# Optimization experiments

Hardware: AMD Instinct MI355X
Metric: run time of the kernel (lower is better)

## Reference

```python
import math
import jax
import jax.numpy as jnp
from jax import lax
import numpy as np

D_MODEL = 1024
BATCH = 8
SEQ = 2048
DEPTH = 2

GRID_W = 64
CTX_LEN = 256
N_BRANCH = 4
D_BRANCH = D_MODEL // N_BRANCH
S5_GROUP = 16
S5_GROUPS = D_BRANCH // S5_GROUP
S5_STATE = 64
HG_HEAD = 64
HG_HEADS = D_BRANCH // HG_HEAD
HG_CHUNK = 16
RET_HEAD = 64
RET_HEADS = D_BRANCH // RET_HEAD
RET_CHUNK = 64
ROPE_BASE = 10000.0
RW_HEAD = 64
RW_HEADS = D_BRANCH // RW_HEAD
RW_LORA = 16
RW_SHIFT_W = 3 * D_BRANCH + 4 * RW_LORA
LN_EPS = 1e-5
RMS_EPS = 1e-6
RW_GN_EPS = 64e-5
DEEPNORM_ALPHA = (2 * DEPTH) ** 0.25
DEEPNORM_BETA = (8 * DEPTH) ** -0.25
IN_WIDTHS = (D_BRANCH, D_BRANCH,
             D_BRANCH, 2 * D_BRANCH, D_BRANCH, D_BRANCH,
             D_BRANCH, D_BRANCH, D_BRANCH, D_BRANCH,
             RW_SHIFT_W, D_BRANCH,
             N_BRANCH * D_MODEL)
D_IN = sum(IN_WIDTHS)


def layer_norm(x):
    xf = x.astype(jnp.float32)
    mu = xf.mean(-1, keepdims=True)
    var = jnp.square(xf - mu).mean(-1, keepdims=True)
    return ((xf - mu) * lax.rsqrt(var + LN_EPS)).astype(x.dtype)


def rms_norm(x):
    xf = x.astype(jnp.float32)
    return xf * lax.rsqrt(jnp.square(xf).mean(-1, keepdims=True) + RMS_EPS)


def split_heads(a, head_dim):
    return a.reshape(*a.shape[:-1], a.shape[-1] // head_dim, head_dim)


def to_dirs(a):
    return jnp.stack([a, jnp.flip(a, axis=1)])


def flip_bwd(a):
    return jnp.stack([a[0], jnp.flip(a[1], axis=1)])


def from_dirs(a):
    return a[0] + jnp.flip(a[1], axis=1)


def _rope_half(x, pos):
    n = x.shape[-1] // 2
    freqs = ROPE_BASE ** (-jnp.arange(n, dtype=jnp.float32) / n)
    ang = pos.astype(jnp.float32)[:, None] * freqs
    cos = jnp.cos(ang)[:, None, :]
    sin = jnp.sin(ang)[:, None, :]
    x1, x2 = x[..., :n], x[..., n:]
    return jnp.concatenate([x1 * cos - x2 * sin, x1 * sin + x2 * cos], axis=-1)


def rotary_2d(x, rows, cols):
    half = x.shape[-1] // 2
    return jnp.concatenate([_rope_half(x[..., :half], rows), _rope_half(x[..., half:], cols)], axis=-1).astype(x.dtype)


def token_shift_centred(x, mu):
    x_prev = jnp.pad(x[:, :-1], ((0, 0), (1, 0), (0, 0)))
    x_next = jnp.pad(x[:, 1:], ((0, 0), (0, 1), (0, 0)))
    return x + mu[0] * (x_prev - x) + mu[1] * (x_next - x)


def _linear_combine(e1, e2):
    a1, b1 = e1
    a2, b2 = e2
    return a1 * a2, a2 * b1 + b2


def s5_mixer(u, lam_re, lam_im, log_dt, b_re, b_im, c_re, c_im, d_skip, h0):
    bsz, t_len, _ = u.shape
    f32 = jnp.float32
    lam = lax.complex(lam_re.astype(f32), lam_im.astype(f32))
    a_bar = jnp.exp(lam * jnp.exp(log_dt.astype(f32))[..., None])
    b_bar = ((a_bar - 1.0) / lam)[..., None] * lax.complex(b_re.astype(f32), b_im.astype(f32))
    ug = to_dirs(u.astype(f32).reshape(bsz, t_len, S5_GROUPS, S5_GROUP)).astype(jnp.complex64)
    bu = jnp.einsum('dgnp,dbtgp->dbtgn', b_bar, ug)
    bu = bu.at[:, :, 0].add(a_bar[:, None] * h0)
    a_seq = jnp.broadcast_to(a_bar[:, None, None], bu.shape)
    _, h = lax.associative_scan(_linear_combine, (a_seq, bu), axis=2)
    c_mat = lax.complex(c_re.astype(f32), c_im.astype(f32))
    y = jnp.einsum('gpn,btgn->btgp', c_mat, from_dirs(h)).real.reshape(bsz, t_len, D_BRANCH)
    return y + d_skip.astype(f32) * u.astype(f32), h[:, :, -1]


def chunk_state_scan(s0, decay, u):
    def step(s, inp):
        dec, uu = inp
        return dec * s + uu, s
    s_last, starts = lax.scan(step, s0, (jnp.moveaxis(decay, 2, 0), jnp.moveaxis(u, 2, 0)))
    return jnp.moveaxis(starts, 0, 2), s_last


def gla_chunkwise(q, k, v, log_f, s0, chunk):
    nd, bsz, t_len, n_h, _ = q.shape
    n = t_len // chunk
    rs = lambda a: a.reshape(nd, bsz, n, chunk, *a.shape[3:])
    q, k, v, log_f = rs(q), rs(k), rs(v), rs(log_f)
    b = jnp.cumsum(log_f, axis=3)
    causal = jnp.tril(jnp.ones((chunk, chunk), dtype=bool))
    diff = b[:, :, :, :, None] - b[:, :, :, None]
    decay = jnp.exp(jnp.where(causal[:, :, None, None], diff, -jnp.inf))
    attn = jnp.einsum('dbntshk,dbnthk,dbnshk->dbntsh', decay, q, k)
    o = jnp.einsum('dbntsh,dbnshv->dbnthv', attn, v)
    b_last = b[:, :, :, -1]
    u = jnp.einsum('dbnshk,dbnshv->dbnhkv', k * jnp.exp(b_last[:, :, :, None] - b), v)
    starts, s_last = chunk_state_scan(s0, jnp.exp(b_last)[..., None], u)
    o = o + jnp.einsum('dbnthk,dbnhkv->dbnthv', q * jnp.exp(b), starts)
    return o.reshape(nd, bsz, t_len, n_h, v.shape[-1]), s_last


def retention_chunkwise(q, k, v, log_gamma, s0):
    nd, bsz, t_len, n_h, _ = q.shape
    L = RET_CHUNK
    n = t_len // L
    rs = lambda a: a.reshape(nd, bsz, n, L, *a.shape[3:])
    q, k, v = rs(q), rs(k), rs(v)
    pos = jnp.arange(L, dtype=jnp.float32)
    rel = pos[:, None] - pos[None, :]
    dmat = jnp.exp(jnp.where((rel >= 0)[None, :, :, None], rel[None, :, :, None] * log_gamma[:, None, None, :], -jnp.inf))
    attn = jnp.einsum('dbnthk,dbnshk->dbntsh', q, k) * dmat[:, None, None]
    o = jnp.einsum('dbntsh,dbnshv->dbnthv', attn, v)
    q_dec = jnp.exp((pos + 1.0)[None, :, None] * log_gamma[:, None, :])
    k_dec = jnp.exp((L - 1.0 - pos)[None, :, None] * log_gamma[:, None, :])
    u = jnp.einsum('dbnshk,dsh,dbnshv->dbnhkv', k, k_dec, v)
    chunk_dec = jnp.broadcast_to(jnp.exp(L * log_gamma)[:, None, None, :, None, None], (nd, 1, n, n_h, 1, 1))
    starts, s_last = chunk_state_scan(s0, chunk_dec, u)
    o = o + jnp.einsum('dbnthk,dth,dbnhkv->dbnthv', q, q_dec, starts)
    return o.reshape(nd, bsz, t_len, n_h, v.shape[-1]), s_last


def _rwkv7_step(s, inp):
    r, w, k, v, kk, a = inp
    sa = jnp.einsum('dbhvk,dbhk->dbhv', s, -kk)
    s = s * w[..., None, :] + sa[..., None] * (kk * a)[..., None, :] + v[..., None] * k[..., None, :]
    return s, jnp.einsum('dbhvk,dbhk->dbhv', s, r)


def rwkv7_mixer(xs, w0, w2, a0, a2, k_k, k_a, r_k, gn_w, gn_b, s0):
    bsz, t_len, _ = xs.shape
    f32 = jnp.float32
    r, k, v, w_lo, a_lo = jnp.split(xs.astype(f32), [D_BRANCH, 2 * D_BRANCH, 3 * D_BRANCH, 3 * D_BRANCH + 2 * RW_LORA], axis=-1)
    w_lo = w_lo.reshape(bsz, t_len, 2, RW_LORA)
    a_lo = a_lo.reshape(bsz, t_len, 2, RW_LORA)
    lw = -jax.nn.softplus(-(w0[:, None, None] + jnp.einsum('btdr,drc->dbtc', jnp.tanh(w_lo), w2))) - 0.5
    decay = jnp.exp(-jnp.exp(lw))
    iclr = jax.nn.sigmoid(a0[:, None, None] + jnp.einsum('btdr,drc->dbtc', a_lo, a2))
    kk = split_heads(k * k_k, RW_HEAD)
    kk = kk / jnp.maximum(jnp.linalg.norm(kk, axis=-1, keepdims=True), 1e-12)
    k_dir = k[None] * (1.0 + (iclr - 1.0) * k_a)
    hs = lambda a: split_heads(a, RW_HEAD)
    seq = (to_dirs(hs(r)), flip_bwd(hs(decay)), flip_bwd(hs(k_dir)), to_dirs(hs(v)), to_dirs(kk), flip_bwd(hs(iclr)))
    s_last, o = lax.scan(_rwkv7_step, s0, tuple(jnp.moveaxis(a, 2, 0) for a in seq))
    o = from_dirs(jnp.moveaxis(o, 0, 2))
    mu = o.mean(-1, keepdims=True)
    var = jnp.square(o - mu).mean(-1, keepdims=True)
    o = ((o - mu) * lax.rsqrt(var + RW_GN_EPS)).reshape(bsz, t_len, D_BRANCH) * gn_w + gn_b
    bonus = (hs(r[None] * k_dir * r_k).sum(-1, keepdims=True) * hs(v)[None]).sum(0)
    return o + bonus.reshape(bsz, t_len, D_BRANCH), s_last


def zero_states(bsz):
    f32 = jnp.float32
    return (jnp.zeros((2, bsz, S5_GROUPS, S5_STATE), jnp.complex64),
            jnp.zeros((2, bsz, HG_HEADS, HG_HEAD, HG_HEAD), f32),
            jnp.zeros((2, bsz, RET_HEADS, RET_HEAD, RET_HEAD), f32),
            jnp.zeros((2, bsz, RW_HEADS, RW_HEAD, RW_HEAD), f32))


def mixer_layer(h, mod, states, grid, lp):
    f32 = jnp.float32
    bsz, t_len, _ = h.shape
    shift, scale, gate = jnp.split(mod, 3, axis=-1)
    u = layer_norm(h) * (1.0 + scale) + shift
    proj = u @ lp['w_in'] + lp['b_in']
    (s5_u, s5_z, hg_q, hg_f, hg_i, hg_z, rt_q, rt_k, rt_v, rt_z, rw_x, rw_z, gate_logits) = jnp.split(
        proj, np.cumsum(IN_WIDTHS)[:-1].tolist(), axis=-1)
    s5_h0, hg_s0, rt_s0, rw_s0 = states

    y, s5_h = s5_mixer(s5_u, lp['s5_lam_re'], lp['s5_lam_im'], lp['s5_log_dt'], lp['s5_b_re'], lp['s5_b_im'],
                       lp['s5_c_re'], lp['s5_c_im'], lp['s5_d'], s5_h0)
    y = jax.nn.gelu(y)
    y_a = y * jax.nn.sigmoid(y @ lp['s5_glu_w'] + lp['s5_glu_b']) * jax.nn.silu(s5_z)

    lb = lp['hg_lb'][:, None, None]
    fgate = lb + (1.0 - lb) * jax.nn.sigmoid(jnp.moveaxis(hg_f.astype(f32).reshape(bsz, t_len, 2, D_BRANCH), 2, 0))
    hh = lambda a: split_heads(a, HG_HEAD)
    o, hg_s = gla_chunkwise(to_dirs(hh(jax.nn.silu(hg_q))), flip_bwd(hh(1.0 - fgate)), to_dirs(hh(hg_i)),
                            flip_bwd(hh(jnp.log(fgate))), hg_s0, HG_CHUNK)
    y_b = rms_norm(from_dirs(o)).reshape(bsz, t_len, D_BRANCH) * lp['hg_norm_w'] * jax.nn.silu(hg_z)

    q = split_heads(rt_q, RET_HEAD)
    k = split_heads(rt_k, RET_HEAD) * RET_HEAD ** -0.5
    if grid is not None:
        q = rotary_2d(q, grid[0], grid[1])
        k = rotary_2d(k, grid[0], grid[1])
    log_gamma = -jnp.exp(lp['ret_decay'].astype(f32))
    o, rt_s = retention_chunkwise(to_dirs(q), to_dirs(k), to_dirs(split_heads(rt_v, RET_HEAD)), log_gamma, rt_s0)
    y_c = rms_norm(from_dirs(o)).reshape(bsz, t_len, D_BRANCH) * jax.nn.silu(rt_z)

    y_d, rw_s = rwkv7_mixer(token_shift_centred(rw_x, lp['rw_mu']), lp['rw_w0'], lp['rw_w2'], lp['rw_a0'],
                            lp['rw_a2'], lp['rw_kk'], lp['rw_ka'], lp['rw_rk'], lp['rw_gn_w'], lp['rw_gn_b'], rw_s0)
    y_d = y_d * jax.nn.silu(rw_z)

# ... rest of the reference not shown
```

## Files before the change

kernel.hip:

```cpp
#include <hip/hip_runtime.h>
#include <hip/hip_bf16.h>
#include <hip/hip_cooperative_groups.h>
#include <cstdio>
namespace cg = cooperative_groups;

typedef __attribute__((ext_vector_type(8))) short bf16x8;
typedef __attribute__((ext_vector_type(4))) float f32x4;
typedef unsigned short u16;

#define D_ 1024
#define NBATCH 8
#define TT 2304
#define MROWS 18432
#define PC 3904
#define DIN 8000
#define C_S5U 0
#define C_S5Z 256
#define C_HGQ 512
#define C_HGF 768
#define C_HGI 1280
#define C_HGZ 1536
#define C_RTQ 1792
#define C_RTK 2048
#define C_RTV 2304
#define C_RTZ 2560
#define C_RWX 2816
#define C_RWZ 3648

#define OFF_WINT   0ul
#define OFF_WBT    (OFF_WINT + 16384000ul)
#define OFF_WOT    (OFF_WBT + 2097152ul)
#define OFF_GLUT   (OFF_WOT + 2097152ul)
#define OFF_U      (OFF_GLUT + 131072ul)
#define OFF_PROJ   (OFF_U + 37748736ul)
#define OFF_HCTX   (OFF_PROJ + 143917056ul)
#define OFF_SCR    (OFF_HCTX + 8388608ul)
#define OFF_RWO    (OFF_SCR)
#define OFF_HGST   (OFF_SCR + 18874368ul)
#define OFF_RTST   (OFF_HGST + 9437184ul)
#define OFF_RETOF  (OFF_SCR + 37748736ul)
#define OFF_S5ST   (OFF_RETOF + 9437184ul)
#define OFF_MODS   (OFF_S5ST + 4718592ul)
#define OFF_HGP    (OFF_MODS + 221184ul)
#define OFF_BONUS  (OFF_HGP + 147456ul)
#define OFF_ROPE   (OFF_BONUS + 589824ul)
#define WS_NEED    (OFF_ROPE + 8192ul)

struct Params {
  const float* in[36];
  float* out;
  char* ws;
};

__device__ __forceinline__ int tid_() { int t = __builtin_amdgcn_workitem_id_x(); asm volatile("" : "+v"(t)); return t; }
__device__ __forceinline__ u16 f2bf(float f) {
  unsigned u = __float_as_uint(f);
  u += 0x7fffu + ((u >> 16) & 1u);
  return (u16)(u >> 16);
}
__device__ __forceinline__ float bf2f(u16 h) { return __uint_as_float(((unsigned)h) << 16); }
__device__ __forceinline__ unsigned pack2(float a, float b) { return (unsigned)f2bf(a) | ((unsigned)f2bf(b) << 16); }
__device__ __forceinline__ float sigmoidf_(float x) { return __builtin_amdgcn_rcpf(1.f + __expf(-x)); }
__device__ __forceinline__ float siluf_(float x) { return x * __builtin_amdgcn_rcpf(1.f + __expf(-x)); }
__device__ __forceinline__ float geluf_(float x) {
  float t = tanhf(0.7978845608028654f * (x + 0.044715f * x * x * x));
  return 0.5f * x * (1.f + t);
}
template <int CTRL>
__device__ __forceinline__ float dppf(float x) {
// ... 131 lines not shown
      *(float4*)(src + i * 256 + lane * 4) = make_float4(v[i*4], v[i*4+1], v[i*4+2], v[i*4+3]);
    }
    if (layer == 1) return;
  }
  int ml = mode == 0 ? 0 : 1;
  float s = 0.f;
#pragma unroll
  for (int i = 0; i < 16; i++) s += v[i];
  float mean = wavesum(s) * (1.f / 1024.f);
  float q2 = 0.f;
#pragma unroll
  for (int i = 0; i < 16; i++) { v[i] -= mean; q2 += v[i] * v[i]; }
  float rstd = rsqrtf(wavesum(q2) * (1.f / 1024.f) + 1e-5f);
  const float* md = (const float*)(p.ws + OFF_MODS) + ((size_t)ml * 9 + modrow_of(row)) * 3072;
  u16* up = (u16*)(p.ws + OFF_U) + (size_t)row * 1024;
#pragma unroll
  for (int i = 0; i < 4; i++) {
    float4 sh = *(const float4*)(md + i * 256 + lane * 4), sc = *(const float4*)(md + 1024 + i * 256 + lane * 4);
    st4bf(up + i * 256 + lane * 4, v[i*4] * rstd * (1.f + sc.x) + sh.x, v[i*4+1] * rstd * (1.f + sc.y) + sh.y,
          v[i*4+2] * rstd * (1.f + sc.z) + sh.z, v[i*4+3] * rstd * (1.f + sc.w) + sh.w);
  }
}

template <int MT, int NT>
__device__ __forceinline__ void gemm_kloop(f32x4 (&acc)[MT][NT], const u16* __restrict__ A, int lda,
                                           const u16* __restrict__ B, int ldb, int K, u16* lds) {
  static_assert(MT == 4, "MT");
  constexpr int BM = MT * 32;
  const int t = tid_(), lane = t & 63, w = t >> 6, wm = w >> 1, wn = w & 1;
  u16* As = lds; u16* Bs = lds + BM * 72;
  const int lr = t >> 3, lc = (t & 7) * 8;
  const unsigned oa = (unsigned)(lr * lda + lc), ob = (unsigned)(lr * ldb + lc);
  const unsigned sa = 32u * (unsigned)lda, sb = 32u * (unsigned)ldb;
  u16* Asw = As + lr * 72 + lc; u16* Bsw = Bs + lr * 72 + lc;
  uint4 ra0, ra1, ra2, ra3, rb0, rb1, rb2, rb3;
  ra0 = *(const uint4*)(A + oa); ra1 = *(const uint4*)(A + (oa + sa)); ra2 = *(const uint4*)(A + (oa + 2 * sa)); ra3 = *(const uint4*)(A + (oa + 3 * sa));
  rb0 = *(const uint4*)(B + ob); rb1 = *(const uint4*)(B + (ob + sb));
  if (NT == 4) { rb2 = *(const uint4*)(B + (ob + 2 * sb)); rb3 = *(const uint4*)(B + (ob + 3 * sb)); }
#pragma unroll 1
  for (int k0 = 0; k0 < K; k0 += 64) {
    __syncthreads();
    *(uint4*)(Asw) = ra0; *(uint4*)(Asw + 32 * 72) = ra1; *(uint4*)(Asw + 64 * 72) = ra2; *(uint4*)(Asw + 96 * 72) = ra3;
    *(uint4*)(Bsw) = rb0; *(uint4*)(Bsw + 32 * 72) = rb1;
    if (NT == 4) { *(uint4*)(Bsw + 64 * 72) = rb2; *(uint4*)(Bsw + 96 * 72) = rb3; }
    __syncthreads();
    {
      const unsigned kn = (k0 + 64 < K) ? k0 + 64 : k0;
      ra0 = *(const uint4*)(A + (oa + kn)); ra1 = *(const uint4*)(A + (oa + sa + kn)); ra2 = *(const uint4*)(A + (oa + 2 * sa + kn)); ra3 = *(const uint4*)(A + (oa + 3 * sa + kn));
      rb0 = *(const uint4*)(B + (ob + kn)); rb1 = *(const uint4*)(B + (ob + sb + kn));
      if (NT == 4) { rb2 = *(const uint4*)(B + (ob + 2 * sb + kn)); rb3 = *(const uint4*)(B + (ob + 3 * sb + kn)); }
    }
#pragma unroll
    for (int kk = 0; kk < 2; kk++) {
      bf16x8 af[MT], bfr[NT];
#pragma unroll
      for (int mt = 0; mt < MT; mt++) af[mt] = *(const bf16x8*)(As + (wm * MT * 16 + mt * 16 + (lane & 15)) * 72 + kk * 32 + (lane >> 4) * 8);
#pragma unroll
      for (int nt = 0; nt < NT; nt++) bfr[nt] = *(const bf16x8*)(Bs + (wn * NT * 16 + nt * 16 + (lane & 15)) * 72 + kk * 32 + (lane >> 4) * 8);
#pragma unroll
      for (int mt = 0; mt < MT; mt++)
#pragma unroll
        for (int nt = 0; nt < NT; nt++)
          acc[mt][nt] = __builtin_amdgcn_mfma_f32_16x16x32_bf16(af[mt], bfr[nt], acc[mt][nt], 0, 0, 0);
    }
  }
}
template <int MT, int NT>
__device__ __forceinline__ void zero_acc(f32x4 (&acc)[MT][NT]) {
#pragma unroll
  for (int i = 0; i < MT; i++)
#pragma unroll
    for (int j = 0; j < NT; j++) acc[i][j] = (f32x4){0.f, 0.f, 0.f, 0.f};
}
__device__ __forceinline__ int tile_m0(int latonly, int tm) {
  if (!latonly) return tm * 128;
  int b = tm >> 4; return b * TT + 256 + (tm & 15) * 128;
}

__device__ void inproj_tile(const Params& p, int layer, int tile, u16* lds) {
  int tm = tile / 31, tn = tile % 31;
  int m0 = tm * 128, n0 = tn * 128;
  f32x4 acc[4][4]; zero_acc(acc);
  gemm_kloop<4, 4>(acc, (const u16*)(p.ws + OFF_U) + (size_t)m0 * 1024, 1024,
                   (const u16*)(p.ws + OFF_WINT) + (size_t)n0 * 1024, 1024, 1024, lds);
  const int lane = tid_() & 63, w = tid_() >> 6, wm = w >> 1, wn = w & 1;
  const float* bias = p.in[7] + (size_t)layer * DIN;
  u16* proj = (u16*)(p.ws + OFF_PROJ);
#pragma unroll
  for (int nt = 0; nt < 4; nt++) {
    int col = n0 + wn * 64 + nt * 16 + (lane & 15);
    if (col < PC) {
      float bv = bias[col];
#pragma unroll
      for (int mt = 0; mt < 4; mt++)
#pragma unroll
        for (int r = 0; r < 4; r++) {
          int row = m0 + wm * 64 + mt * 16 + (lane >> 4) * 4 + r;
          proj[(size_t)row * PC + col] = f2bf(acc[mt][nt][r] + bv);
        }
    }
  }
}
__device__ void glu_tile(const Params& p, int layer, int latonly, int tile, u16* lds) {
  int tm = tile >> 1, tn = tile & 1;
  int m0 = tile_m0(latonly, tm), n0 = tn * 128;
  f32x4 acc[4][4]; zero_acc(acc);
  u16* proj = (u16*)(p.ws + OFF_PROJ);
  gemm_kloop<4, 4>(acc, proj + (size_t)m0 * PC + C_S5U, PC, (const u16*)(p.ws + OFF_GLUT) + (size_t)n0 * 256, 256, 256, lds);
  const int lane = tid_() & 63, w = tid_() >> 6, wm = w >> 1, wn = w & 1;
  const float* bias = p.in[17] + layer * 256;
#pragma unroll
  for (int nt = 0; nt < 4; nt++) {
    int col = n0 + wn * 64 + nt * 16 + (lane & 15);
    float bv = bias[col];
#pragma unroll
    for (int mt = 0; mt < 4; mt++)
#pragma unroll
      for (int r = 0; r < 4; r++) {
        int row = m0 + wm * 64 + mt * 16 + (lane >> 4) * 4 + r;
        float y = bf2f(proj[(size_t)row * PC + C_S5U + col]);
        float z = bf2f(proj[(size_t)row * PC + C_S5Z + col]);
        proj[(size_t)row * PC + C_S5Z + col] = f2bf(y * sigmoidf_(acc[mt][nt][r] + bv) * siluf_(z));
      }
  }
}
__device__ void merge_tile(const Params& p, int layer, int latonly, int tile, u16* lds) {
  int tm = tile >> 4, tn = tile & 15;
  int m0 = tile_m0(latonly, tm), n0 = tn * 64;
  f32x4 accm[4][2]; zero_acc(accm);
  const u16* proj = (const u16*)(p.ws + OFF_PROJ);
  const int lane = tid_() & 63, w = tid_() >> 6, wm = w >> 1, wn = w & 1;
  const float* bias = p.in[7] + (size_t)layer * DIN + PC;
#pragma unroll 1
  for (int k = 0; k < 4; k++) {
    const int ycol = k == 0 ? C_S5Z : (k == 1 ? C_HGQ : (k == 2 ? C_RTQ : C_RWZ));
    f32x4 accb[4][2]; zero_acc(accb);
    gemm_kloop<4, 2>(accb, proj + (size_t)m0 * PC + ycol, PC,
                     (const u16*)(p.ws + OFF_WBT) + ((size_t)k * 1024 + n0) * 256, 256, 256, lds);
    f32x4 accg[4][2]; zero_acc(accg);
    gemm_kloop<4, 2>(accg, (const u16*)(p.ws + OFF_U) + (size_t)m0 * 1024, 1024,
                     (const u16*)(p.ws + OFF_WINT) + ((size_t)PC + k * 1024 + n0) * 1024, 1024, 1024, lds);
#pragma unroll
    for (int nt = 0; nt < 2; nt++) {
      float bv = bias[k * 1024 + n0 + wn * 32 + nt * 16 + (lane & 15)];
#pragma unroll
      for (int mt = 0; mt < 4; mt++)
#pragma unroll
        for (int r = 0; r < 4; r++) accm[mt][nt][r] += sigmoidf_(accg[mt][nt][r] + bv) * accb[mt][nt][r];
    }
  }
  u16* mg = (u16*)(p.ws + OFF_SCR);
#pragma unroll
  for (int nt = 0; nt < 2; nt++) {
    int col = n0 + wn * 32 + nt * 16 + (lane & 15);
#pragma unroll
    for (int mt = 0; mt < 4; mt++)
#pragma unroll
      for (int r = 0; r < 4; r++) {
        int row = m0 + wm * 64 + mt * 16 + (lane >> 4) * 4 + r;
        mg[(size_t)row * 1024 + col] = f2bf(accm[mt][nt][r]);
      }
  }
}
__device__ void outproj_tile(const Params& p, int layer, int latonly, int tile, u16* lds) {
  int tm = tile >> 3, tn = tile & 7;
  int m0 = tile_m0(latonly, tm), n0 = tn * 128;
  f32x4 acc[4][4]; zero_acc(acc);
  gemm_kloop<4, 4>(acc, (const u16*)(p.ws + OFF_SCR) + (size_t)m0 * 1024, 1024,
                   (const u16*)(p.ws + OFF_WOT) + (size_t)n0 * 1024, 1024, 1024, lds);
  const int lane = tid_() & 63, w = tid_() >> 6, wm = w >> 1, wn = w & 1;
  const float* bias = p.in[33] + layer * 1024;
  const float* mods = (const float*)(p.ws + OFF_MODS) + (size_t)layer * 9 * 3072;
#pragma unroll
  for (int mt = 0; mt < 4; mt++)
#pragma unroll
    for (int r = 0; r < 4; r++) {
      int row = m0 + wm * 64 + mt * 16 + (lane >> 4) * 4 + r;
      const float* hi = hin_ptr(p, layer, row);
      float* ho = hout_ptr(p, row);
      const float* gate = mods + (size_t)modrow_of(row) * 3072 + 2048;
#pragma unroll
      for (int nt = 0; nt < 4; nt++) {
        int col = n0 + wn * 64 + nt * 16 + (lane & 15);
        ho[col] = 1.4142135623730951f * hi[col] + gate[col] * (acc[mt][nt][r] + bias[col]);
      }
    }
}

// ... 17 lines not shown
  const float* mu1 = mu0 + 832;
  __syncthreads();
  for (int i = t; i < 1024; i += 256) {
    int rr = i >> 6, c = i & 63;
    sh_w2[i] = p.in[23][(((size_t)layer * 2 + d) * 16 + rr) * 256 + h * 64 + c];
    sh_a2[i] = p.in[25][(((size_t)layer * 2 + d) * 16 + rr) * 256 + h * 64 + c];
  }
  const int pst = t >> 4, cq = t & 15;
  const int ch0 = h * 64 + cq * 4;
  float mur0[4], mur1[4], muk0[4], muk1[4], w0v[4], a0v[4], kkw[4], kaw[4], rkw[4];
#pragma unroll
  for (int i = 0; i < 4; i++) {
    mur0[i] = mu0[ch0 + i]; mur1[i] = mu1[ch0 + i];
    muk0[i] = mu0[256 + ch0 + i]; muk1[i] = mu1[256 + ch0 + i];
    w0v[i] = p.in[22][((size_t)layer * 2 + d) * 256 + ch0 + i];
    a0v[i] = p.in[24][((size_t)layer * 2 + d) * 256 + ch0 + i];
    kkw[i] = p.in[26][layer * 256 + ch0 + i];
    kaw[i] = p.in[27][layer * 256 + ch0 + i];
    rkw[i] = p.in[28][layer * 256 + ch0 + i];
  }
  const int vch = 512 + h * 64 + rq * 16 + cq;
  const float muv0 = mu0[vch], muv1 = mu1[vch];
  const int lidx0 = t * 2;
  const int rl = t >> 4, ks = t & 15;
  float4 S = make_float4(0.f, 0.f, 0.f, 0.f);
  u16 lx[2], lxp[2], lxn[2];
  uint2 rr_c, rr_p, rr_n, rk_c, rk_p, rk_n;
  u16 rv_c, rv_p, rv_n;
  auto fetch = [&](int s0) {
#pragma unroll
    for (int e = 0; e < 2; e++) {
      int idx = lidx0 + e; int st2 = idx >> 5, q = idx & 31;
      int j = jmap(d, s0 + st2);
      int col = q < 16 ? (768 + d * 16 + q) : (800 + d * 16 + (q - 16));
      const u16* pr = proj + ((size_t)(b * TT + j)) * PC + C_RWX + col;
      lx[e] = pr[0];
      lxp[e] = has_prev(j) ? pr[-PC] : (u16)0;
      lxn[e] = has_next(j) ? pr[PC] : (u16)0;
    }
    int j = jmap(d, s0 + pst);
    const u16* pr = proj + ((size_t)(b * TT + j)) * PC + C_RWX;
    const u16* prp = has_prev(j) ? pr - PC : pr;
    const u16* prn = has_next(j) ? pr + PC : pr;
    rr_c = *(const uint2*)(pr + ch0); rr_p = *(const uint2*)(prp + ch0); rr_n = *(const uint2*)(prn + ch0);
    rk_c = *(const uint2*)(pr + 256 + ch0); rk_p = *(const uint2*)(prp + 256 + ch0); rk_n = *(const uint2*)(prn + 256 + ch0);
    rv_c = pr[vch]; rv_p = prp[vch]; rv_n = prn[vch];
  };
  auto unpack4 = [](uint2 v, float (&o)[4]) {
    o[0] = __uint_as_float(v.x << 16); o[1] = __uint_as_float(v.x & 0xffff0000u);
    o[2] = __uint_as_float(v.y << 16); o[3] = __uint_as_float(v.y & 0xffff0000u);
  };
  fetch(0);
  for (int s0 = 0; s0 < TT; s0 += 16) {
#pragma unroll
    for (int e = 0; e < 2; e++) {
      int idx = lidx0 + e; int q = idx & 31;
      int col = q < 16 ? (768 + d * 16 + q) : (800 + d * 16 + (q - 16));
      float x = bf2f(lx[e]), xp = bf2f(lxp[e]), xn = bf2f(lxn[e]);
      float xs = x + mu0[col] * (xp - x) + mu1[col] * (xn - x);
      sh_lora[idx] = q < 16 ? tanhf(xs) : xs;
    }
    __syncthreads();
    const int jcur = jmap(d, s0 + pst);
    {
      const float hpf = has_prev(jcur) ? 1.f : 0.f, hnf = has_next(jcur) ? 1.f : 0.f;
      float r4[4], k4[4], t0[4], t1[4];
      unpack4(rr_c, r4); unpack4(rr_p, t0); unpack4(rr_n, t1);
#pragma unroll
      for (int i = 0; i < 4; i++) r4[i] = r4[i] + mur0[i] * (t0[i] * hpf - r4[i]) + mur1[i] * (t1[i] * hnf - r4[i]);
      unpack4(rk_c, k4); unpack4(rk_p, t0); unpack4(rk_n, t1);
#pragma unroll
      for (int i = 0; i < 4; i++) k4[i] = k4[i] + muk0[i] * (t0[i] * hpf - k4[i]) + muk1[i] * (t1[i] * hnf - k4[i]);
      float wl[4], al[4];
#pragma unroll
      for (int i = 0; i < 4; i++) { wl[i] = w0v[i]; al[i] = a0v[i]; }
#pragma unroll
      for (int rr = 0; rr < 16; rr++) {
        float lw_ = sh_lora[pst * 32 + rr], la_ = sh_lora[pst * 32 + 16 + rr];
        float4 w2 = *(const float4*)(sh_w2 + rr * 64 + cq * 4);
        float4 a2 = *(const float4*)(sh_a2 + rr * 64 + cq * 4);
        wl[0] += lw_ * w2.x; wl[1] += lw_ * w2.y; wl[2] += lw_ * w2.z; wl[3] += lw_ * w2.w;
        al[0] += la_ * a2.x; al[1] += la_ * a2.y; al[2] += la_ * a2.z; al[3] += la_ * a2.w;
      }
// ... 1 lines not shown
      float ss = 0.f, bon = 0.f;
#pragma unroll
      for (int i = 0; i < 4; i++) {
        float a = wl[i];
        float lw = fminf(a, 0.f) - __logf(1.f + __expf(-fabsf(a))) - 0.5f;
        wv[i] = __expf(-__expf(lw));
        float ic = sigmoidf_(al[i]);
        float kr = k4[i] * kkw[i];
        kk[i] = kr; ss += kr * kr;
        kd[i] = k4[i] * (1.f + (ic - 1.f) * kaw[i]);
        bb[i] = ic;
        bon += r4[i] * kd[i] * rkw[i];
      }
      ss = allsum16(ss); bon = allsum16(bon);
      float inv = 1.f / fmaxf(sqrtf(ss), 1e-12f);
#pragma unroll
      for (int i = 0; i < 4; i++) { kk[i] *= inv; bb[i] *= kk[i]; }
      *(float4*)(sh_r + pst * 64 + cq * 4) = make_float4(r4[0], r4[1], r4[2], r4[3]);
      *(float4*)(sh_w + pst * 64 + cq * 4) = make_float4(wv[0], wv[1], wv[2], wv[3]);
      *(float4*)(sh_k + pst * 64 + cq * 4) = make_float4(kd[0], kd[1], kd[2], kd[3]);
      *(float4*)(sh_kk + pst * 64 + cq * 4) = make_float4(kk[0], kk[1], kk[2], kk[3]);
      *(float4*)(sh_b + pst * 64 + cq * 4) = make_float4(bb[0], bb[1], bb[2], bb[3]);
      if (rq == 0 && cq == 0) bonus[(size_t)(b * TT + jcur) * 4 + h] = bon;
      float xv = bf2f(rv_c);
      sh_v[pst * 16 + cq] = xv + muv0 * (bf2f(rv_p) * hpf - xv) + muv1 * (bf2f(rv_n) * hnf - xv);
    }
    __syncthreads();
    if (s0 + 16 < TT) fetch(s0 + 16);
#pragma unroll 4
    for (int st = 0; st < 16; st++) {
      float4 kk4 = *(const float4*)(sh_kk + st * 64 + ks * 4);
      float4 w4 = *(const float4*)(sh_w + st * 64 + ks * 4);
      float4 b4 = *(const float4*)(sh_b + st * 64 + ks * 4);
      float4 k4 = *(const float4*)(sh_k + st * 64 + ks * 4);
      float4 r4 = *(const float4*)(sh_r + st * 64 + ks * 4);
      float vv = sh_v[st * 16 + rl];
      float sa = -((S.x * kk4.x + S.y * kk4.y) + (S.z * kk4.z + S.w * kk4.w));
      sa = allsum16(sa);
      S.x = S.x * w4.x + (sa * b4.x + vv * k4.x);
      S.y = S.y * w4.y + (sa * b4.y + vv * k4.y);
      S.z = S.z * w4.z + (sa * b4.z + vv * k4.z);
      S.w = S.w * w4.w + (sa * b4.w + vv * k4.w);
      float o = (S.x * r4.x + S.y * r4.y) + (S.z * r4.z + S.w * r4.w);
      o = allsum16(o);
      if (ks == 0) sh_o[st * 16 + rl] = o;
    }
    __syncthreads();
    rwo[(size_t)(b * TT + jcur) * 256 + h * 64 + rq * 16 + cq] = f2bf(sh_o[pst * 16 + cq]);
  }
}

__device__ void rwkv_combine_row(const Params& p, int layer, int row) {
  const int lane = tid_() & 63, h = tid_() >> 6;
  const int ch = h * 64 + lane;
  int b = row / TT, j = row - b * TT;
  const u16* rwo = (const u16*)(p.ws + OFF_RWO);
  float o = bf2f(rwo[(size_t)row * 256 + ch]) + bf2f(rwo[(size_t)MROWS * 256 + (size_t)row * 256 + ch]);
  float mean = wavesum(o) * (1.f / 64.f);
  float dlt = o - mean;
  float var = wavesum(dlt * dlt) * (1.f / 64.f);
  float on = dlt * rsqrtf(var + 64e-5f) * p.in[29][layer * 256 + ch] + p.in[30][layer * 256 + ch];
  u16* proj = (u16*)(p.ws + OFF_PROJ);
  u16* pr = proj + (size_t)row * PC;
  const float* mu0 = p.in[21] + (size_t)layer * 2 * 832; const float* mu1 = mu0 + 832;
  int vc = C_RWX + 512 + ch;
  float xv = bf2f(pr[vc]);
  float xvp = has_prev(j) ? bf2f(pr[vc - PC]) : 0.f;
  float xvn = has_next(j) ? bf2f(pr[vc + PC]) : 0.f;
  float v = xv + mu0[512 + ch] * (xvp - xv) + mu1[512 + ch] * (xvn - xv);
// ... 290 lines not shown
    }
  }
}
__device__ void s5_carry_task(const Params& p, int layer, int task) {
  int e = task * 256 + tid_();
  int n = e & 63, g = (e >> 6) & 15, d = e >> 13;
  float lre = p.in[8][(((size_t)layer * 2 + d) * 16 + g) * 64 + n];
  float lim = p.in[9][(((size_t)layer * 2 + d) * 16 + g) * 64 + n];
  float dt = __expf(p.in[10][((size_t)layer * 2 + d) * 16 + g]);
  float mag = __expf(lre * dt * 64.f);
  float sn, cs; sincosf(lim * dt * 64.f, &sn, &cs);
  float are = mag * cs, aim = mag * sn;
  float2* st5 = (float2*)(p.ws + OFF_S5ST) + (size_t)(e >> 6) * 36 * 64 + n;
  float sre = 0.f, sim = 0.f;
  for (int c = 0; c < 36; c++) {
    float2 E = st5[(size_t)c * 64];
    st5[(size_t)c * 64] = make_float2(sre, sim);
    float nre = are * sre - aim * sim + E.x;
    float nim = are * sim + aim * sre + E.y;
    sre = nre; sim = nim;
  }
}

#define LDS_FLOATS 11776
#define SYNC() grid.sync()

__global__ void __launch_bounds__(256, 2) fwd_megakernel(Params p) {
  cg::grid_group grid = cg::this_grid();
  __shared__ __attribute__((aligned(16))) float lds[LDS_FLOATS];
  const int bid = blockIdx.x, nb = gridDim.x, t = tid_();

  for (int task = bid; task < N_CONVERT_TASKS + 96 + 1; task += nb) {
    if (task < 96) mods_task(p, task, lds);
    else if (task == 96) {
      float* rope = (float*)(p.ws + OFF_ROPE);
      for (int i = t; i < 1024; i += 256) {
        int pos = i >> 4, fi = i & 15;
        float fr = powf(10000.f, -(float)fi / 16.f);
        float ang = (float)pos * fr;
        rope[i * 2] = cosf(ang); rope[i * 2 + 1] = sinf(ang);
      }
    } else convert_task(p, 0, task - 97, lds);
  }
  SYNC();
  for (int task = bid; task < MROWS / 4; task += nb) ln_row(p, 0, 0, task * 4 + (t >> 6));
  SYNC();

  for (int layer = 0; layer < 2; layer++) {
    const int latonly = layer;
    for (int task = bid; task < 144 * 31; task += nb) inproj_tile(p, layer, task, (u16*)lds);
    SYNC();
    {
      const int NREST = 1152 + 1152;
      if (nb >= 384) {
        if (bid < 256) rwkv_scan_task(p, layer, bid, lds);
        else for (int task = bid - 256; task < NREST; task += nb - 256) {
          if (task < 1152) gla_p1_task(p, layer, task, lds); else s5_task<1>(p, layer, task - 1152, lds);
        }
      } else {
        for (int task = bid; task < 256 + NREST; task += nb) {
          if (task < 256) rwkv_scan_task(p, layer, task, lds);
          else if (task < 256 + 1152) gla_p1_task(p, layer, task - 256, lds);
          else s5_task<1>(p, layer, task - 256 - 1152, lds);
        }
      }
    }
    SYNC();
    for (int task = bid; task < 2048 + 64 + MROWS; task += nb) {
      if (task < 2048) gla_carry_task(p, layer, task);
      else if (task < 2048 + 64) s5_carry_task(p, layer, task - 2048);
      else {
        int row = task - 2048 - 64;
        if (!(latonly && (row % TT) < 256)) rwkv_combine_row(p, layer, row);
      }
    }
    SYNC();
    {
      const int ncg = latonly ? 8 : 9, ncs = latonly ? 32 : 36;
      const int NG = 64 * ncg, NS = 32 * ncs;
      for (int task = bid; task < NG + NS; task += nb) {
        if (task < NG) {
          int nc = task % ncg + (latonly ? 1 : 0); int q = task / ncg; int h = q & 3; q >>= 2; int b = q & 7; int mx = q >> 3;
          gla_p2_task(p, layer, mx, b, h, nc, lds);
        } else {
          int q = task - NG; int gq = q & 3; q >>= 2; int nc = q % ncs + (latonly ? 4 : 0); int b = q / ncs;
          s5_task<2>(p, layer, ((b * 36 + nc) << 2) | gq, lds);
        }
      }
    }
    SYNC();
    {
      const int ntm = latonly ? 128 : 144;
      for (int task = bid; task < ntm * 2; task += nb) glu_tile(p, layer, latonly, task, (u16*)lds);
    }
    SYNC();
    {
      const int ntm = latonly ? 128 : 144;
      for (int task = bid; task < ntm * 16; task += nb) merge_tile(p, layer, latonly, task, (u16*)lds);
    }
    SYNC();
    {
      const int ntm = latonly ? 128 : 144;
      for (int task = bid; task < ntm * 8; task += nb) outproj_tile(p, layer, latonly, task, (u16*)lds);
    }
    SYNC();
    if (layer == 0) {
      for (int task = bid; task < MROWS / 4 + N_CONVERT_TASKS; task += nb) {
        if (task < N_CONVERT_TASKS) convert_task(p, 1, task, lds);
        else ln_row(p, 1, 0, (task - N_CONVERT_TASKS) * 4 + (t >> 6));
      }
      SYNC();
    } else {
      for (int task = bid; task < NBATCH * 2048 / 4; task += nb) {
        int r = task * 4 + (t >> 6); int b = r >> 11, tl = r & 2047;
        ln_row(p, 1, 1, b * TT + 256 + tl);
      }
    }
  }
}

extern "C" void kernel_launch(void* const* d_in, const int* in_sizes, int n_in,
                              void* d_out, int out_size, void* d_ws, size_t ws_size,
                              hipStream_t stream) {
  static int grid_blocks = 0;
  if (!grid_blocks) {
    int dev = 0, cus = 0, per_cu = 0;
// ... 17 lines not shown
```

Before: 5.067 ms.

## Double-buffer GEMM k-loop, XCD-aware tile mapping, sub-group barriers, RWKV scan prefetch

The GEMM k-loop moves from a single LDS stage to two ping-pong LDS stages with register prefetch, which enlarges the LDS footprint. Tile-to-block assignment becomes XCD-aware and grouped so that neighbouring M tiles share L2 on the same chiplet. The GLA/S5 phase-1, carry and phase-2 stages now sync through a counter barrier over only the non-RWKV blocks, which lets them overlap the RWKV scan instead of waiting on grid-wide syncs. The RWKV combine is moved into the GLU stage, and the RWKV scan loop prefetches shared-memory operands one step ahead and hoists the mu loads. The larger LDS use may reduce occupancy, and the custom barrier depends on the counter being reset correctly.

```diff
diff --git a/kernel.hip b/kernel.hip
--- a/kernel.hip
+++ b/kernel.hip
@@ -44,7 +44,8 @@
 #define OFF_HGP    (OFF_MODS + 221184ul)
 #define OFF_BONUS  (OFF_HGP + 147456ul)
 #define OFF_ROPE   (OFF_BONUS + 589824ul)
-#define WS_NEED    (OFF_ROPE + 8192ul)
+#define OFF_BAR    (OFF_ROPE + 8192ul)
+#define WS_NEED    (OFF_BAR + 256ul)
 
 struct Params {
   const float* in[36];
@@ -222,47 +223,60 @@
   }
 }
 
+#define STAGE_LOAD(P, kk_) do { const unsigned k_ = (kk_); \
+  P##a0 = *(const uint4*)(A + (oa + k_)); P##a1 = *(const uint4*)(A + (oa + sa + k_)); \
+  P##a2 = *(const uint4*)(A + (oa + 2 * sa + k_)); P##a3 = *(const uint4*)(A + (oa + 3 * sa + k_)); \
+  P##b0 = *(const uint4*)(B + (ob + k_)); P##b1 = *(const uint4*)(B + (ob + sb + k_)); \
+  if (NT == 4) { P##b2 = *(const uint4*)(B + (ob + 2 * sb + k_)); P##b3 = *(const uint4*)(B + (ob + 3 * sb + k_)); } } while (0)
+#define STAGE_WRITE(P, Asw, Bsw) do { \
+  *(uint4*)(Asw) = P##a0; *(uint4*)((Asw) + 32 * 72) = P##a1; *(uint4*)((Asw) + 64 * 72) = P##a2; *(uint4*)((Asw) + 96 * 72) = P##a3; \
+  *(uint4*)(Bsw) = P##b0; *(uint4*)((Bsw) + 32 * 72) = P##b1; \
+  if (NT == 4) { *(uint4*)((Bsw) + 64 * 72) = P##b2; *(uint4*)((Bsw) + 96 * 72) = P##b3; } } while (0)
+template <int MT, int NT>
+__device__ __forceinline__ void stage_compute(f32x4 (&acc)[MT][NT], const u16* As, const u16* Bs, int lane, int wm, int wn) {
+#pragma unroll
+  for (int kk = 0; kk < 2; kk++) {
+    bf16x8 af[MT], bfr[NT];
+#pragma unroll
+    for (int mt = 0; mt < MT; mt++) af[mt] = *(const bf16x8*)(As + (wm * MT * 16 + mt * 16 + (lane & 15)) * 72 + kk * 32 + (lane >> 4) * 8);
+#pragma unroll
+    for (int nt = 0; nt < NT; nt++) bfr[nt] = *(const bf16x8*)(Bs + (wn * NT * 16 + nt * 16 + (lane & 15)) * 72 + kk * 32 + (lane >> 4) * 8);
+#pragma unroll
+    for (int mt = 0; mt < MT; mt++)
+#pragma unroll
+      for (int nt = 0; nt < NT; nt++)
+        acc[mt][nt] = __builtin_amdgcn_mfma_f32_16x16x32_bf16(af[mt], bfr[nt], acc[mt][nt], 0, 0, 0);
+  }
+}
 template <int MT, int NT>
 __device__ __forceinline__ void gemm_kloop(f32x4 (&acc)[MT][NT], const u16* __restrict__ A, int lda,
                                            const u16* __restrict__ B, int ldb, int K, u16* lds) {
   static_assert(MT == 4, "MT");
-  constexpr int BM = MT * 32;
+  constexpr int BM = MT * 32, BN = NT * 32, SS = (BM + BN) * 72;
   const int t = tid_(), lane = t & 63, w = t >> 6, wm = w >> 1, wn = w & 1;
-  u16* As = lds; u16* Bs = lds + BM * 72;
+  u16* As0 = lds; u16* Bs0 = lds + BM * 72; u16* As1 = lds + SS; u16* Bs1 = lds + SS + BM * 72;
   const int lr = t >> 3, lc = (t & 7) * 8;
   const unsigned oa = (unsigned)(lr * lda + lc), ob = (unsigned)(lr * ldb + lc);
   const unsigned sa = 32u * (unsigned)lda, sb = 32u * (unsigned)ldb;
-  u16* Asw = As + lr * 72 + lc; u16* Bsw = Bs + lr * 72 + lc;
-  uint4 ra0, ra1, ra2, ra3, rb0, rb1, rb2, rb3;
-  ra0 = *(const uint4*)(A + oa); ra1 = *(const uint4*)(A + (oa + sa)); ra2 = *(const uint4*)(A + (oa + 2 * sa)); ra3 = *(const uint4*)(A + (oa + 3 * sa));
-  rb0 = *(const uint4*)(B + ob); rb1 = *(const uint4*)(B + (ob + sb));
-  if (NT == 4) { rb2 = *(const uint4*)(B + (ob + 2 * sb)); rb3 = *(const uint4*)(B + (ob + 3 * sb)); }
+  const int swo = lr * 72 + lc;
+  const unsigned klast = (unsigned)(K - 64);
+  uint4 R0a0, R0a1, R0a2, R0a3, R0b0, R0b1, R0b2, R0b3, R1a0, R1a1, R1a2, R1a3, R1b0, R1b1, R1b2, R1b3;
+  STAGE_LOAD(R0, 0u);
+  STAGE_LOAD(R1, 64u);
+  __syncthreads();
+  STAGE_WRITE(R0, As0 + swo, Bs0 + swo);
+  STAGE_LOAD(R0, 128u < klast ? 128u : klast);
+  __syncthreads();
 #pragma unroll 1
-  for (int k0 = 0; k0 < K; k0 += 64) {
+  for (int k0 = 0; k0 < K; k0 += 128) {
+    STAGE_WRITE(R1, As1 + swo, Bs1 + swo);
+    { unsigned kn = (unsigned)k0 + 192u; STAGE_LOAD(R1, kn < klast ? kn : klast); }
+    stage_compute<MT, NT>(acc, As0, Bs0, lane, wm, wn);
     __syncthreads();
-    *(uint4*)(Asw) = ra0; *(uint4*)(Asw + 32 * 72) = ra1; *(uint4*)(Asw + 64 * 72) = ra2; *(uint4*)(Asw + 96 * 72) = ra3;
-    *(uint4*)(Bsw) = rb0; *(uint4*)(Bsw + 32 * 72) = rb1;
-    if (NT == 4) { *(uint4*)(Bsw + 64 * 72) = rb2; *(uint4*)(Bsw + 96 * 72) = rb3; }
+    STAGE_WRITE(R0, As0 + swo, Bs0 + swo);
+    { unsigned kn = (unsigned)k0 + 256u; STAGE_LOAD(R0, kn < klast ? kn : klast); }
+    stage_compute<MT, NT>(acc, As1, Bs1, lane, wm, wn);
     __syncthreads();
-    {
-      const unsigned kn = (k0 + 64 < K) ? k0 + 64 : k0;
-      ra0 = *(const uint4*)(A + (oa + kn)); ra1 = *(const uint4*)(A + (oa + sa + kn)); ra2 = *(const uint4*)(A + (oa + 2 * sa + kn)); ra3 = *(const uint4*)(A + (oa + 3 * sa + kn));
-      rb0 = *(const uint4*)(B + (ob + kn)); rb1 = *(const uint4*)(B + (ob + sb + kn));
-      if (NT == 4) { rb2 = *(const uint4*)(B + (ob + 2 * sb + kn)); rb3 = *(const uint4*)(B + (ob + 3 * sb + kn)); }
-    }
-#pragma unroll
-    for (int kk = 0; kk < 2; kk++) {
-      bf16x8 af[MT], bfr[NT];
-#pragma unroll
-      for (int mt = 0; mt < MT; mt++) af[mt] = *(const bf16x8*)(As + (wm * MT * 16 + mt * 16 + (lane & 15)) * 72 + kk * 32 + (lane >> 4) * 8);
-#pragma unroll
-      for (int nt = 0; nt < NT; nt++) bfr[nt] = *(const bf16x8*)(Bs + (wn * NT * 16 + nt * 16 + (lane & 15)) * 72 + kk * 32 + (lane >> 4) * 8);
-#pragma unroll
-      for (int mt = 0; mt < MT; mt++)
-#pragma unroll
-        for (int nt = 0; nt < NT; nt++)
-          acc[mt][nt] = __builtin_amdgcn_mfma_f32_16x16x32_bf16(af[mt], bfr[nt], acc[mt][nt], 0, 0, 0);
-    }
   }
 }
 template <int MT, int NT>
@@ -277,8 +291,20 @@
   int b = tm >> 4; return b * TT + 256 + (tm & 15) * 128;
 }
 
-__device__ void inproj_tile(const Params& p, int layer, int tile, u16* lds) {
-  int tm = tile / 31, tn = tile % 31;
+__device__ __forceinline__ bool xcd_tile(int it, int bid, int nb, int NTM, int NTN, int G, int& tm, int& tn) {
+  const int xcd = bid & 7, lb = bid >> 3, nlb = nb >> 3, tmx = NTM >> 3;
+  const int idx = it * nlb + lb;
+  if (idx >= tmx * NTN) return false;
+  const int full = tmx / G;
+  int g = idx / (G * NTN);
+  if (g > full) g = full;
+  const int r = idx - g * G * NTN;
+  const int gs = (g < full) ? G : (tmx - full * G);
+  tn = r / gs;
+  tm = xcd * tmx + g * G + (r - tn * gs);
+  return true;
+}
+__device__ void inproj_tile(const Params& p, int layer, int tm, int tn, u16* lds) {
   int m0 = tm * 128, n0 = tn * 128;
   f32x4 acc[4][4]; zero_acc(acc);
   gemm_kloop<4, 4>(acc, (const u16*)(p.ws + OFF_U) + (size_t)m0 * 1024, 1024,
@@ -301,8 +327,7 @@
     }
   }
 }
-__device__ void glu_tile(const Params& p, int layer, int latonly, int tile, u16* lds) {
-  int tm = tile >> 1, tn = tile & 1;
+__device__ void glu_tile(const Params& p, int layer, int latonly, int tm, int tn, u16* lds) {
   int m0 = tile_m0(latonly, tm), n0 = tn * 128;
   f32x4 acc[4][4]; zero_acc(acc);
   u16* proj = (u16*)(p.ws + OFF_PROJ);
@@ -324,8 +349,7 @@
       }
   }
 }
-__device__ void merge_tile(const Params& p, int layer, int latonly, int tile, u16* lds) {
-  int tm = tile >> 4, tn = tile & 15;
+__device__ void merge_tile(const Params& p, int layer, int latonly, int tm, int tn, u16* lds) {
   int m0 = tile_m0(latonly, tm), n0 = tn * 64;
   f32x4 accm[4][2]; zero_acc(accm);
   const u16* proj = (const u16*)(p.ws + OFF_PROJ);
@@ -362,8 +386,7 @@
       }
   }
 }
-__device__ void outproj_tile(const Params& p, int layer, int latonly, int tile, u16* lds) {
-  int tm = tile >> 3, tn = tile & 7;
+__device__ void outproj_tile(const Params& p, int layer, int latonly, int tm, int tn, u16* lds) {
   int m0 = tile_m0(latonly, tm), n0 = tn * 128;
   f32x4 acc[4][4]; zero_acc(acc);
   gemm_kloop<4, 4>(acc, (const u16*)(p.ws + OFF_SCR) + (size_t)m0 * 1024, 1024,
@@ -427,21 +450,26 @@
   const int vch = 512 + h * 64 + rq * 16 + cq;
   const float muv0 = mu0[vch], muv1 = mu1[vch];
   const int lidx0 = t * 2;
+  float lmu00, lmu01, lmu10, lmu11;
+  {
+    int q = lidx0 & 31;
+    int col = q < 16 ? (768 + d * 16 + q) : (800 + d * 16 + (q - 16));
+    lmu00 = mu0[col]; lmu01 = mu0[col + 1]; lmu10 = mu1[col]; lmu11 = mu1[col + 1];
+  }
   const int rl = t >> 4, ks = t & 15;
   float4 S = make_float4(0.f, 0.f, 0.f, 0.f);
-  u16 lx[2], lxp[2], lxn[2];
+  unsigned lx0 = 0, lx1 = 0, lxp0 = 0, lxp1 = 0, lxn0 = 0, lxn1 = 0;
   uint2 rr_c, rr_p, rr_n, rk_c, rk_p, rk_n;
-  u16 rv_c, rv_p, rv_n;
+  unsigned rv_c, rv_p, rv_n;
   auto fetch = [&](int s0) {
-#pragma unroll
-    for (int e = 0; e < 2; e++) {
-      int idx = lidx0 + e; int st2 = idx >> 5, q = idx & 31;
+    {
+      int st2 = lidx0 >> 5, q = lidx0 & 31;
       int j = jmap(d, s0 + st2);
       int col = q < 16 ? (768 + d * 16 + q) : (800 + d * 16 + (q - 16));
       const u16* pr = proj + ((size_t)(b * TT + j)) * PC + C_RWX + col;
-      lx[e] = pr[0];
-      lxp[e] = has_prev(j) ? pr[-PC] : (u16)0;
-      lxn[e] = has_next(j) ? pr[PC] : (u16)0;
+      const u16* prp = has_prev(j) ? pr - PC : pr;
+      const u16* prn = has_next(j) ? pr + PC : pr;
+      lx0 = pr[0]; lx1 = pr[1]; lxp0 = prp[0]; lxp1 = prp[1]; lxn0 = prn[0]; lxn1 = prn[1];
     }
     int j = jmap(d, s0 + pst);
     const u16* pr = proj + ((size_t)(b * TT + j)) * PC + C_RWX;
@@ -457,13 +485,15 @@
   };
   fetch(0);
   for (int s0 = 0; s0 < TT; s0 += 16) {
-#pragma unroll
-    for (int e = 0; e < 2; e++) {
-      int idx = lidx0 + e; int q = idx & 31;
-      int col = q < 16 ? (768 + d * 16 + q) : (800 + d * 16 + (q - 16));
-      float x = bf2f(lx[e]), xp = bf2f(lxp[e]), xn = bf2f(lxn[e]);
-      float xs = x + mu0[col] * (xp - x) + mu1[col] * (xn - x);
-      sh_lora[idx] = q < 16 ? tanhf(xs) : xs;
+    {
+      int st2 = lidx0 >> 5, q = lidx0 & 31;
+      int ja = jmap(d, s0 + st2);
+      const float hpa = has_prev(ja) ? 1.f : 0.f, hna = has_next(ja) ? 1.f : 0.f;
+      float x0 = __uint_as_float(lx0 << 16), x1 = __uint_as_float(lx1 << 16);
+      float xs0 = x0 + lmu00 * (__uint_as_float(lxp0 << 16) * hpa - x0) + lmu10 * (__uint_as_float(lxn0 << 16) * hna - x0);
+      float xs1 = x1 + lmu01 * (__uint_as_float(lxp1 << 16) * hpa - x1) + lmu11 * (__uint_as_float(lxn1 << 16) * hna - x1);
+      if (q < 16) { xs0 = tanhf(xs0); xs1 = tanhf(xs1); }
+      *(float2*)(sh_lora + lidx0) = make_float2(xs0, xs1);
     }
     __syncthreads();
     const int jcur = jmap(d, s0 + pst);
@@ -511,29 +541,37 @@
       *(float4*)(sh_kk + pst * 64 + cq * 4) = make_float4(kk[0], kk[1], kk[2], kk[3]);
       *(float4*)(sh_b + pst * 64 + cq * 4) = make_float4(bb[0], bb[1], bb[2], bb[3]);
       if (rq == 0 && cq == 0) bonus[(size_t)(b * TT + jcur) * 4 + h] = bon;
-      float xv = bf2f(rv_c);
-      sh_v[pst * 16 + cq] = xv + muv0 * (bf2f(rv_p) * hpf - xv) + muv1 * (bf2f(rv_n) * hnf - xv);
+      float xv = __uint_as_float(rv_c << 16);
+      sh_v[pst * 16 + cq] = xv + muv0 * (__uint_as_float(rv_p << 16) * hpf - xv) + muv1 * (__uint_as_float(rv_n << 16) * hnf - xv);
     }
     __syncthreads();
     if (s0 + 16 < TT) fetch(s0 + 16);
-#pragma unroll 4
-    for (int st = 0; st < 16; st++) {
-      float4 kk4 = *(const float4*)(sh_kk + st * 64 + ks * 4);
-      float4 w4 = *(const float4*)(sh_w + st * 64 + ks * 4);
-      float4 b4 = *(const float4*)(sh_b + st * 64 + ks * 4);
-      float4 k4 = *(const float4*)(sh_k + st * 64 + ks * 4);
-      float4 r4 = *(const float4*)(sh_r + st * 64 + ks * 4);
-      float vv = sh_v[st * 16 + rl];
-      float sa = -((S.x * kk4.x + S.y * kk4.y) + (S.z * kk4.z + S.w * kk4.w));
-      sa = allsum16(sa);
-      S.x = S.x * w4.x + (sa * b4.x + vv * k4.x);
-      S.y = S.y * w4.y + (sa * b4.y + vv * k4.y);
-      S.z = S.z * w4.z + (sa * b4.z + vv * k4.z);
-      S.w = S.w * w4.w + (sa * b4.w + vv * k4.w);
-      float o = (S.x * r4.x + S.y * r4.y) + (S.z * r4.z + S.w * r4.w);
-      o = allsum16(o);
-      if (ks == 0) sh_o[st * 16 + rl] = o;
-    }
+    float oacc = 0.f;
+    {
+      float4 nkk = *(const float4*)(sh_kk + ks * 4), nw = *(const float4*)(sh_w + ks * 4), nb4 = *(const float4*)(sh_b + ks * 4);
+      float4 nk = *(const float4*)(sh_k + ks * 4), nr = *(const float4*)(sh_r + ks * 4);
+      float nv = sh_v[rl];
+#pragma unroll 2
+      for (int st = 0; st < 16; st++) {
+        const float4 kk4 = nkk, w4 = nw, b4 = nb4, k4 = nk, r4 = nr; const float vv = nv;
+        {
+          const int sn = (st + 1) & 15;
+          nkk = *(const float4*)(sh_kk + sn * 64 + ks * 4); nw = *(const float4*)(sh_w + sn * 64 + ks * 4);
+          nb4 = *(const float4*)(sh_b + sn * 64 + ks * 4); nk = *(const float4*)(sh_k + sn * 64 + ks * 4);
+          nr = *(const float4*)(sh_r + sn * 64 + ks * 4); nv = sh_v[sn * 16 + rl];
+        }
+        float sa = -((S.x * kk4.x + S.y * kk4.y) + (S.z * kk4.z + S.w * kk4.w));
+        sa = allsum16(sa);
+        S.x = S.x * w4.x + (sa * b4.x + vv * k4.x);
+        S.y = S.y * w4.y + (sa * b4.y + vv * k4.y);
+        S.z = S.z * w4.z + (sa * b4.z + vv * k4.z);
+        S.w = S.w * w4.w + (sa * b4.w + vv * k4.w);
+        float o = (S.x * r4.x + S.y * r4.y) + (S.z * r4.z + S.w * r4.w);
+        o = allsum16(o);
+        oacc = (ks == st) ? o : oacc;
+      }
+    }
+    sh_o[ks * 16 + rl] = oacc;
     __syncthreads();
     rwo[(size_t)(b * TT + jcur) * 256 + h * 64 + rq * 16 + cq] = f2bf(sh_o[pst * 16 + cq]);
   }
@@ -870,7 +908,17 @@
   }
 }
 
-#define LDS_FLOATS 11776
+__device__ __forceinline__ void group_barrier(unsigned* cnt, unsigned target) {
+  __syncthreads();
+  if (tid_() == 0) {
+    __threadfence();
+    __hip_atomic_fetch_add(cnt, 1u, __ATOMIC_RELAXED, __HIP_MEMORY_SCOPE_AGENT);
+    while (__hip_atomic_load(cnt, __ATOMIC_RELAXED, __HIP_MEMORY_SCOPE_AGENT) < target) __builtin_amdgcn_s_sleep(2);
+    __threadfence();
+  }
+  __syncthreads();
+}
+#define LDS_FLOATS 18432
 #define SYNC() grid.sync()
 
 __global__ void __launch_bounds__(256, 2) fwd_megakernel(Params p) {
@@ -881,6 +929,7 @@
   for (int task = bid; task < N_CONVERT_TASKS + 96 + 1; task += nb) {
     if (task < 96) mods_task(p, task, lds);
     else if (task == 96) {
+      if (t == 0) *(unsigned*)(p.ws + OFF_BAR) = 0u;
       float* rope = (float*)(p.ws + OFF_ROPE);
       for (int i = t; i < 1024; i += 256) {
         int pos = i >> 4, fi = i & 15;
@@ -896,37 +945,13 @@
 
   for (int layer = 0; layer < 2; layer++) {
     const int latonly = layer;
-    for (int task = bid; task < 144 * 31; task += nb) inproj_tile(p, layer, task, (u16*)lds);
-    SYNC();
-    {
-      const int NREST = 1152 + 1152;
-      if (nb >= 384) {
-        if (bid < 256) rwkv_scan_task(p, layer, bid, lds);
-        else for (int task = bid - 256; task < NREST; task += nb - 256) {
-          if (task < 1152) gla_p1_task(p, layer, task, lds); else s5_task<1>(p, layer, task - 1152, lds);
-        }
-      } else {
-        for (int task = bid; task < 256 + NREST; task += nb) {
-          if (task < 256) rwkv_scan_task(p, layer, task, lds);
-          else if (task < 256 + 1152) gla_p1_task(p, layer, task - 256, lds);
-          else s5_task<1>(p, layer, task - 256 - 1152, lds);
-        }
-      }
-    }
-    SYNC();
-    for (int task = bid; task < 2048 + 64 + MROWS; task += nb) {
-      if (task < 2048) gla_carry_task(p, layer, task);
-      else if (task < 2048 + 64) s5_carry_task(p, layer, task - 2048);
-      else {
-        int row = task - 2048 - 64;
-        if (!(latonly && (row % TT) < 256)) rwkv_combine_row(p, layer, row);
-      }
-    }
+    if ((nb & 7) == 0) { int tm, tn; for (int it = 0; xcd_tile(it, bid, nb, 144, 31, 6, tm, tn); it++) inproj_tile(p, layer, tm, tn, (u16*)lds); }
+    else for (int task = bid; task < 144 * 31; task += nb) inproj_tile(p, layer, task / 31, task % 31, (u16*)lds);
     SYNC();
     {
       const int ncg = latonly ? 8 : 9, ncs = latonly ? 32 : 36;
       const int NG = 64 * ncg, NS = 32 * ncs;
-      for (int task = bid; task < NG + NS; task += nb) {
+      auto p2_task = [&](int task) {
         if (task < NG) {
           int nc = task % ncg + (latonly ? 1 : 0); int q = task / ncg; int h = q & 3; q >>= 2; int b = q & 7; int mx = q >> 3;
           gla_p2_task(p, layer, mx, b, h, nc, lds);
@@ -934,22 +959,59 @@
           int q = task - NG; int gq = q & 3; q >>= 2; int nc = q % ncs + (latonly ? 4 : 0); int b = q / ncs;
           s5_task<2>(p, layer, ((b * 36 + nc) << 2) | gq, lds);
         }
+      };
+      if (nb >= 384) {
+        if (bid < 256) rwkv_scan_task(p, layer, bid, lds);
+        else {
+          const int gb = bid - 256, ng = nb - 256;
+          unsigned* bar = (unsigned*)(p.ws + OFF_BAR);
+          for (int task = gb; task < 2304; task += ng) {
+            if (task < 1152) gla_p1_task(p, layer, task, lds); else s5_task<1>(p, layer, task - 1152, lds);
+          }
+          group_barrier(bar, (unsigned)ng * (2u * layer + 1u));
+          for (int task = gb; task < 2048 + 64; task += ng) {
+            if (task < 2048) gla_carry_task(p, layer, task); else s5_carry_task(p, layer, task - 2048);
+          }
+          group_barrier(bar, (unsigned)ng * (2u * layer + 2u));
+          for (int task = gb; task < NG + NS; task += ng) p2_task(task);
+        }
+        SYNC();
+      } else {
+        for (int task = bid; task < 256 + 2304; task += nb) {
+          if (task < 256) rwkv_scan_task(p, layer, task, lds);
+          else if (task < 256 + 1152) gla_p1_task(p, layer, task - 256, lds);
+          else s5_task<1>(p, layer, task - 256 - 1152, lds);
+        }
+        SYNC();
+        for (int task = bid; task < 2048 + 64; task += nb) {
+          if (task < 2048) gla_carry_task(p, layer, task); else s5_carry_task(p, layer, task - 2048);
+        }
+        SYNC();
+        for (int task = bid; task < NG + NS; task += nb) p2_task(task);
+        SYNC();
+      }
+    }
+    {
+      const int ntm = latonly ? 128 : 144;
+      for (int task = bid; task < ntm * 2 + MROWS; task += nb) {
+        if (task < ntm * 2) glu_tile(p, layer, latonly, task >> 1, task & 1, (u16*)lds);
+        else {
+          int row = task - ntm * 2;
+          if (!(latonly && (row % TT) < 256)) rwkv_combine_row(p, layer, row);
+        }
       }
     }
     SYNC();
     {
       const int ntm = latonly ? 128 : 144;
-      for (int task = bid; task < ntm * 2; task += nb) glu_tile(p, layer, latonly, task, (u16*)lds);
+      if ((nb & 7) == 0) { int tm, tn; for (int it = 0; xcd_tile(it, bid, nb, ntm, 16, 8, tm, tn); it++) merge_tile(p, layer, latonly, tm, tn, (u16*)lds); }
+      else for (int task = bid; task < ntm * 16; task += nb) merge_tile(p, layer, latonly, task >> 4, task & 15, (u16*)lds);
     }
     SYNC();
     {
       const int ntm = latonly ? 128 : 144;
-      for (int task = bid; task < ntm * 16; task += nb) merge_tile(p, layer, latonly, task, (u16*)lds);
-    }
-    SYNC();
-    {
-      const int ntm = latonly ? 128 : 144;
-      for (int task = bid; task < ntm * 8; task += nb) outproj_tile(p, layer, latonly, task, (u16*)lds);
+      if ((nb & 7) == 0) { int tm, tn; for (int it = 0; xcd_tile(it, bid, nb, ntm, 8, 8, tm, tn); it++) outproj_tile(p, layer, latonly, tm, tn, (u16*)lds); }
+      else for (int task = bid; task < ntm * 8; task += nb) outproj_tile(p, layer, latonly, task >> 3, task & 7, (u16*)lds);
     }
     SYNC();
     if (layer == 0) {
```

New measurement: 4.664 ms. -8.0%, faster.
